# Kernel optimization log

Hardware: AMD Instinct MI355X
Metric: run time of the kernel (lower is better)

Reference implementation:

```python
import jax
import jax.numpy as jnp
from jax import lax

D_MODEL = 4096
BATCH = 2
SEQ = 4096
DEPTH = 2
DEC_BATCH = 8
DEC_SEQ = 16
PAST_LEN = 1024

CHUNK = 64
N_AB = (DEPTH + 1) // 2
N_C = DEPTH // 2
D_A = D_MODEL // 2
A_GROUPS = 8
A_GROUP_DIM = D_A // A_GROUPS
GMLP_CHUNK = 128
D_B = D_MODEL // 2
H_B = 16
DH_B = D_B // H_B
Q_BLOCK = 128
AB_IN = 2 * D_A + 3 * D_B + H_B
H_C = 8
DK_C = D_MODEL // (2 * H_C)
DV_C = D_MODEL // H_C
C_IN = 2 * H_C * DK_C + 2 * H_C * DV_C + 2 * H_C
D_FF = -(-8 * D_MODEL // (3 * 256)) * 256
EPS = 1e-6
FOX_FORGET_BIAS = 3.0
MLSTM_FORGET_BIAS = 3.0


def rmsnorm(x, g):
    x32 = x.astype(jnp.float32)
    y = x32 * lax.rsqrt(jnp.mean(x32 * x32, axis=-1, keepdims=True) + EPS)
    return (y * g.astype(jnp.float32)).astype(x.dtype)


def swiglu(h, w_gate, w_up, w_down):
    return (jax.nn.silu(h @ w_gate) * (h @ w_up)) @ w_down


def gmlp_spatial_gate(u, v, w_s, b):
    B, T, _ = u.shape
    L = min(T, GMLP_CHUNK)
    nc = T // L
    w = jnp.tril(w_s[:, :L, :L])
    vc = v.reshape(B, nc, L, A_GROUPS, A_GROUP_DIM)
    gate = jnp.einsum('grs,bcsgd->bcrgd', w, vc) + b[:, :L].T[None, None, :, :, None]
    return (u.reshape(B, nc, L, A_GROUPS, A_GROUP_DIM) * gate).reshape(B, T, D_A)


def fox_block(qb, cq, k, v, ck, qpos):
    s = jnp.einsum('bqhd,bkhd->bhqk', qb, k, preferred_element_type=jnp.float32) * (DH_B ** -0.5)
    s = s + cq[..., :, None] - ck[..., None, :]
    kpos = jnp.arange(k.shape[1])
    s = jnp.where(kpos[None, :] <= qpos[:, None], s, -jnp.inf)
    p = jax.nn.softmax(s, axis=-1)
    return jnp.einsum('bhqk,bkhd->bqhd', p.astype(v.dtype), v)


def ab_project(h, w_in, b_f):
    B, T, _ = h.shape
    cuts = [D_A, 2 * D_A, 2 * D_A + D_B, 2 * D_A + 2 * D_B, 2 * D_A + 3 * D_B]
    u, va, q, k, vb, f_pre = jnp.split(h @ w_in, cuts, axis=-1)
    logf = jax.nn.log_sigmoid(f_pre.astype(jnp.float32) + b_f.astype(jnp.float32))
    q = q.reshape(B, T, H_B, DH_B)
    k = k.reshape(B, T, H_B, DH_B)
    vb = vb.reshape(B, T, H_B, DH_B)
    return u, va, q, k, vb, logf


def ab_merge(a, o, w_out):
    B, T, _ = a.shape
    return jnp.concatenate([a.astype(o.dtype), o.reshape(B, T, D_B)], axis=-1) @ w_out


def ab_prompt(h, w_in, w_s, b_gm, b_f, w_out):
    B, T, _ = h.shape
    u, va, q, k, v, logf = ab_project(h, w_in, b_f)
    a = gmlp_spatial_gate(u, va, w_s, b_gm)
    ck = jnp.cumsum(logf, axis=1).transpose(0, 2, 1)

    def query_block(i):
        start = i * Q_BLOCK
        qb = lax.dynamic_slice_in_dim(q, start, Q_BLOCK, axis=1)
        cq = lax.dynamic_slice_in_dim(ck, start, Q_BLOCK, axis=2)
        return fox_block(qb, cq, k, v, ck, start + jnp.arange(Q_BLOCK))

    o = lax.map(query_block, jnp.arange(T // Q_BLOCK))
    o = jnp.moveaxis(o, 0, 1).reshape(B, T, H_B, DH_B)
    y = ab_merge(a, o, w_out).astype(h.dtype)
    return y, k, v, logf


def ab_sample(h, cache_k, cache_v, cache_logf, w_in, w_s, b_gm, b_f, w_out):
    B, S, _ = h.shape
    P = cache_k.shape[1]
    u, va, q, k, v, logf = ab_project(h, w_in, b_f)
    a = gmlp_spatial_gate(u, va, w_s, b_gm)
    k_all = jnp.concatenate([cache_k.astype(k.dtype), k], axis=1)
    v_all = jnp.concatenate([cache_v.astype(v.dtype), v], axis=1)
    lf_all = jnp.concatenate([cache_logf.astype(jnp.float32), logf], axis=1)
    ck = jnp.cumsum(lf_all, axis=1).transpose(0, 2, 1)
    o = fox_block(q, ck[:, :, P:], k_all, v_all, ck, P + jnp.arange(S))
    y = ab_merge(a, o, w_out).astype(h.dtype)
    return y, k, v, logf, va


def mlstm_chunk(carry, inp):
    c, n, m = carry
    q, k, v, ig, lf = inp
    L = q.shape[2]
    causal = jnp.tril(jnp.ones((L, L), dtype=bool))
    b = jnp.cumsum(lf, axis=-1)
    dlog = jnp.where(causal, b[..., :, None] - b[..., None, :] + ig[..., None, :], -jnp.inf)
    g = b + m[..., None]
    m_t = jnp.maximum(g, jnp.max(dlog, axis=-1))
    w_intra = jnp.exp(dlog - m_t[..., None])
    w_inter = jnp.exp(g - m_t)
    s = jnp.einsum('bhtd,bhsd->bhts', q, k) * w_intra
    num = jnp.einsum('bhts,bhsv->bhtv', s, v) + w_inter[..., None] * jnp.einsum('bhtd,bhdv->bhtv', q, c)
    den = jnp.sum(s, axis=-1) + w_inter * jnp.einsum('bhtd,bhd->bht', q, n)
    h = num / jnp.maximum(jnp.abs(den), jnp.exp(-m_t))[..., None]
    b_end = b[..., -1]
    to_end = b_end[..., None] - b + ig
    m_new = jnp.maximum(b_end + m, jnp.max(to_end, axis=-1))
    w_s = jnp.exp(to_end - m_new[..., None])
    w_c = jnp.exp(b_end + m - m_new)
    c_new = w_c[..., None, None] * c + jnp.einsum('bhsd,bhsv->bhdv', k * w_s[..., None], v)
    n_new = w_c[..., None] * n + jnp.einsum('bhs,bhsd->bhd', w_s, k)
    return (c_new, n_new, m_new), h


def mlstm_mixer(h, c0, n0, m0, w_in, b_i, b_f, g_norm, w_out):
    B, T, _ = h.shape
    cuts = [H_C * DK_C, 2 * H_C * DK_C, 2 * H_C * DK_C + H_C * DV_C,
            2 * H_C * DK_C + 2 * H_C * DV_C, 2 * H_C * DK_C + 2 * H_C * DV_C + H_C]
    q, k, v, o_pre, i_pre, f_pre = jnp.split(h @ w_in, cuts, axis=-1)
    q = q.reshape(B, T, H_C, DK_C).transpose(0, 2, 1, 3).astype(jnp.float32)
    k = k.reshape(B, T, H_C, DK_C).transpose(0, 2, 1, 3).astype(jnp.float32) * (DK_C ** -0.5)
    v = v.reshape(B, T, H_C, DV_C).transpose(0, 2, 1, 3).astype(jnp.float32)
    ig = (i_pre.astype(jnp.float32) + b_i.astype(jnp.float32)).transpose(0, 2, 1)
    lf = jax.nn.log_sigmoid(f_pre.astype(jnp.float32) + b_f.astype(jnp.float32)).transpose(0, 2, 1)
    L = min(T, CHUNK)
    nc = T // L

    def blocks(t):
        return jnp.moveaxis(t.reshape((B, H_C, nc, L) + t.shape[3:]), 2, 0)

    init = (c0.astype(jnp.float32), n0.astype(jnp.float32), m0.astype(jnp.float32))
    (c, n, m), hs = lax.scan(mlstm_chunk, init, (blocks(q), blocks(k), blocks(v), blocks(ig), blocks(lf)))
    hs = jnp.moveaxis(hs, 0, 2).reshape(B, H_C, T, DV_C).transpose(0, 2, 1, 3)
    hn = hs * lax.rsqrt(jnp.mean(hs * hs, axis=-1, keepdims=True) + EPS) * g_norm.astype(jnp.float32).reshape(H_C, DV_C)
    out = jax.nn.sigmoid(o_pre.astype(jnp.float32)) * hn.reshape(B, T, H_C * DV_C)
    y = out.astype(h.dtype) @ w_out
    return y, c, n, m


def setup_inputs(seed: int = 0) -> dict:
    key = jax.random.key(seed)
    ks = jax.random.split(key, 24)

    def nrm(k, shape, scale):
        return jax.random.normal(k, shape, jnp.float32) * scale

    return {
        'x_prompt': nrm(ks[0], (BATCH, SEQ, D_MODEL), 1.0),
        'x_sample': nrm(ks[1], (DEC_BATCH, DEC_SEQ, D_MODEL), 1.0),
        'cache_fox_k': nrm(ks[2], (N_AB, DEC_BATCH, PAST_LEN, H_B, DH_B), 1.0),
        'cache_fox_v': nrm(ks[3], (N_AB, DEC_BATCH, PAST_LEN, H_B, DH_B), 1.0),
        'cache_fox_logf': jax.nn.log_sigmoid(FOX_FORGET_BIAS + nrm(ks[4], (N_AB, DEC_BATCH, PAST_LEN, H_B), 1.0)),
        'state_mlstm_c': nrm(ks[5], (N_C, DEC_BATCH, H_C, DK_C, DV_C), 0.1),
        'state_mlstm_n': nrm(ks[6], (N_C, DEC_BATCH, H_C, DK_C), 0.1),
        'state_mlstm_m': nrm(ks[7], (N_C, DEC_BATCH, H_C), 1.0),
        'norm_mix': 1.0 + nrm(ks[8], (DEPTH, D_MODEL), 0.02),
        'norm_ffn': 1.0 + nrm(ks[9], (DEPTH, D_MODEL), 0.02),
        'norm_final': 1.0 + nrm(ks[10], (D_MODEL,), 0.02),
        'ab_w_in': nrm(ks[11], (N_AB, D_MODEL, AB_IN), D_MODEL ** -0.5),
        'ab_w_out': nrm(ks[12], (N_AB, D_A + D_B, D_MODEL), (D_A + D_B) ** -0.5),
        'gmlp_w_s': nrm(ks[13], (N_AB, A_GROUPS, GMLP_CHUNK, GMLP_CHUNK), GMLP_CHUNK ** -0.5),
        'gmlp_b': 1.0 + nrm(ks[14], (N_AB, A_GROUPS, GMLP_CHUNK), 0.02),
        'fox_b_f': FOX_FORGET_BIAS + nrm(ks[15], (N_AB, H_B), 0.1),
        'c_w_in': nrm(ks[16], (N_C, D_MODEL, C_IN), D_MODEL ** -0.5),
        'c_b_i': nrm(ks[17], (N_C, H_C), 0.1),
        'c_b_f': MLSTM_FORGET_BIAS + nrm(ks[18], (N_C, H_C), 0.1),
        'c_head_norm': 1.0 + nrm(ks[19], (N_C, H_C * DV_C), 0.02),
        'c_w_out': nrm(ks[20], (N_C, H_C * DV_C, D_MODEL), (H_C * DV_C) ** -0.5),
        'ffn_w_gate': nrm(ks[21], (DEPTH, D_MODEL, D_FF), D_MODEL ** -0.5),
        'ffn_w_up': nrm(ks[22], (DEPTH, D_MODEL, D_FF), D_MODEL ** -0.5),
        'ffn_w_down': nrm(ks[23], (DEPTH, D_FF, D_MODEL), D_FF ** -0.5),
    }


def reference(x_prompt, x_sample, cache_fox_k, cache_fox_v, cache_fox_logf, state_mlstm_c, state_mlstm_n,
              state_mlstm_m, norm_mix, norm_ffn, norm_final, ab_w_in, ab_w_out, gmlp_w_s, gmlp_b, fox_b_f,
              c_w_in, c_b_i, c_b_f, c_head_norm, c_w_out, ffn_w_gate, ffn_w_up, ffn_w_down):
    yp, ys = x_prompt, x_sample
    pk, pv, plf, pc, pn, pm = [], [], [], [], [], []
    sk, sv, slf, sgv, sc, sn, sm = [], [], [], [], [], [], []
    for layer in range(DEPTH):
        j = layer // 2
        hp = rmsnorm(yp, norm_mix[layer])
        hs = rmsnorm(ys, norm_mix[layer])
        if layer % 2 == 0:
            mp, k_p, v_p, lf_p = ab_prompt(hp, ab_w_in[j], gmlp_w_s[j], gmlp_b[j], fox_b_f[j], ab_w_out[j])
            ms, k_s, v_s, lf_s, gv_s = ab_sample(hs, cache_fox_k[j], cache_fox_v[j], cache_fox_logf[j],
                                                 ab_w_in[j], gmlp_w_s[j], gmlp_b[j], fox_b_f[j], ab_w_out[j])
            pk.append(k_p); pv.append(v_p); plf.append(lf_p)
            sk.append(k_s); sv.append(v_s); slf.append(lf_s); sgv.append(gv_s)
        else:
            bp = yp.shape[0]
            c0 = jnp.zeros((bp, H_C, DK_C, DV_C), jnp.float32)
            n0 = jnp.zeros((bp, H_C, DK_C), jnp.float32)
            m0 = jnp.zeros((bp, H_C), jnp.float32)
            mp, c_p, n_p, m_p = mlstm_mixer(hp, c0, n0, m0, c_w_in[j], c_b_i[j], c_b_f[j], c_head_norm[j], c_w_out[j])
            ms, c_s, n_s, m_s = mlstm_mixer(hs, state_mlstm_c[j], state_mlstm_n[j], state_mlstm_m[j],
                                            c_w_in[j], c_b_i[j], c_b_f[j], c_head_norm[j], c_w_out[j])
            pc.append(c_p); pn.append(n_p); pm.append(m_p)
            sc.append(c_s); sn.append(n_s); sm.append(m_s)
        yp = yp + mp
        ys = ys + ms
        yp = yp + swiglu(rmsnorm(yp, norm_ffn[layer]), ffn_w_gate[layer], ffn_w_up[layer], ffn_w_down[layer])
        ys = ys + swiglu(rmsnorm(ys, norm_ffn[layer]), ffn_w_gate[layer], ffn_w_up[layer], ffn_w_down[layer])
    yp = rmsnorm(yp, norm_final)
    ys = rmsnorm(ys, norm_final)
    return (yp, ys, jnp.stack(pk), jnp.stack(pv), jnp.stack(plf), jnp.stack(pc), jnp.stack(pn), jnp.stack(pm),
            jnp.stack(sk), jnp.stack(sv), jnp.stack(slf), jnp.stack(sgv), jnp.stack(sc), jnp.stack(sn), jnp.stack(sm))
```

## Files before the change

### kernel.hip

```cpp
#include <hip/hip_runtime.h>
#include <cstdio>
#include <cstdint>
namespace pg8 {
#define PG8_LAS __attribute__((address_space(3)))
typedef unsigned short bf16_t;
typedef short bf16x8 __attribute__((ext_vector_type(8)));
typedef float f32x4 __attribute__((ext_vector_type(4)));
typedef unsigned u32x4 __attribute__((ext_vector_type(4)));
constexpr int BM = 256, BK = 64, HALF = 128, HTB = HALF * BK * 2  , STAGE_BYTES = 8 * HTB, NXCD = 8, WGM = 8;

__host__ __device__ __forceinline__ int lds_byte(int r, int c) { const int st = (r >> 4) * 2 + (c >> 5), rr = r & 15, cc = c & 31, ob = rr * 64 + cc * 2; return st * 1024 + (ob ^ (((ob >> 9) & 1) << 5)); }
__host__ __device__ __forceinline__ void stage_rc(int b, int& R, int& C) { const int st = b / 1024, sb = b % 1024, swz = sb ^ (((sb >> 9) & 1) << 5); R = (st >> 1) * 16 + swz / 64; C = (st & 1) * 32 + (swz % 64) / 2; }
__host__ __device__ __forceinline__ int perm32(int rho) { const int n = rho >> 4, i = rho & 15; return 8 * (i >> 2) + 4 * n + (i & 3); }

struct Unit { int pm, pn, kt0, nkt, slab; };
struct Gemm { const bf16_t* A; const bf16_t* Bt; int M, N, K; };

struct StaticOrder {
    int nM, nN, nwg, G, c, ktiles;
    __host__ __device__ void init(int M, int N, int K, int G_, int c_) { nM = M / BM; nN = N / BM; nwg = nM * nN; G = G_; c = c_; ktiles = K / BK; }
    __host__ __device__ bool next(int i, Unit& u) const {
        const long L = (long)i * G + c; if (L >= nwg) return false;
        int wgid = (int)L; { const int q = nwg / NXCD, r = nwg % NXCD, xcd = wgid % NXCD, off = wgid / NXCD; wgid = (xcd < r ? xcd * (q + 1) : r * (q + 1) + (xcd - r) * q) + off; }
        const int nig = WGM * nN, gid = wgid / nig, fm = gid * WGM, gsz = (nM - fm) < WGM ? (nM - fm) : WGM;
// ... 695 lines not shown
        qpos[qt] = qpos0 + 16 * qt + fr; cq2[qt] = ck[qpos[qt]]; mrow[qt] = -1e30f; lrow[qt] = 0.f;
#pragma unroll
        for (int c = 0; c < 8; ++c) oacc[qt][c] = (f32x4){0.f, 0.f, 0.f, 0.f};
    }
    bf16x8 kreg[2], vreg[2];
    attn_load_tile<SAMPLE>(C, PROJ, b, h, ntiles - 1, kreg, vreg);
#define ATTN_STEP(IT, TBOFF) do { const int j = ntiles - 1 - (IT); LAS unsigned char* tb = lds + (TBOFF); \
_Pragma("unroll") \
        for (int i = 0; i < 2; ++i) { const int id = C.tid + 512 * i, r = id >> 4, ch = id & 15; \
            *(LAS bf16x8*)(tb + AT::KT + r * AT::TSTR + ch * 16) = kreg[i]; *(LAS bf16x8*)(tb + AT::VT + r * AT::TSTR + ch * 16) = vreg[i]; } \
        __syncthreads(); \
        if (j > 0) attn_load_tile<SAMPLE>(C, PROJ, b, h, j - 1, kreg, vreg); \
        const int key0 = 64 * j; \
        if (active && key0 <= qpos0 + 31) { \
        const bool need_mask = key0 + 63 > qpos0; \
        f32x4 s[2][4]; \
_Pragma("unroll") \
        for (int qt = 0; qt < 2; ++qt) \
_Pragma("unroll") \
            for (int kt = 0; kt < 4; ++kt) s[qt][kt] = (f32x4){0.f, 0.f, 0.f, 0.f}; \
_Pragma("unroll") \
        for (int kt = 0; kt < 4; ++kt) { \
_Pragma("unroll") \
            for (int kk = 0; kk < 4; ++kk) { const bf16x8 kf = *(const LAS bf16x8*)(tb + AT::KT + (16 * kt + fr) * AT::TSTR + (32 * kk + 8 * fq) * 2); \
_Pragma("unroll") \
                for (int qt = 0; qt < 2; ++qt) s[qt][kt] = __builtin_amdgcn_mfma_f32_16x16x32_bf16(kf, qf[qt][kk], s[qt][kt], 0, 0, 0); } \
            __builtin_amdgcn_sched_barrier(0); } \
_Pragma("unroll") \
        for (int kt = 0; kt < 4; ++kt) { const f32x4 cb = *(const LAS f32x4*)(ck + key0 + 16 * kt + 4 * fq); \
_Pragma("unroll") \
            for (int qt = 0; qt < 2; ++qt) \
_Pragma("unroll") \
                for (int r = 0; r < 4; ++r) s[qt][kt][r] = s[qt][kt][r] * AT::C2 + (cq2[qt] - cb[r]); } \
        if (need_mask) { \
_Pragma("unroll") \
            for (int kt = 0; kt < 4; ++kt) \
_Pragma("unroll") \
                for (int qt = 0; qt < 2; ++qt) \
_Pragma("unroll") \
                    for (int r = 0; r < 4; ++r) if (key0 + 16 * kt + 4 * fq + r > qpos[qt]) s[qt][kt][r] = -__builtin_inff(); } \
        bf16x8 pf[2][2]; \
_Pragma("unroll") \
        for (int qt = 0; qt < 2; ++qt) { \
            float tmax = s[qt][0][0]; \
_Pragma("unroll") \
            for (int kt = 0; kt < 4; ++kt) \
_Pragma("unroll") \
                for (int r = 0; r < 4; ++r) tmax = fmaxf(tmax, s[qt][kt][r]); \
            tmax = fmaxf(tmax, __shfl_xor(tmax, 16)); tmax = fmaxf(tmax, __shfl_xor(tmax, 32)); \
            if (__any(tmax > mrow[qt])) { \
                const float mn = fmaxf(mrow[qt], tmax), alpha = __builtin_amdgcn_exp2f(mrow[qt] - mn); mrow[qt] = mn; lrow[qt] *= alpha; \
_Pragma("unroll") \
                for (int c = 0; c < 8; ++c) oacc[qt][c] = oacc[qt][c] * alpha; } \
            const float mn = mrow[qt]; float psum = 0.f; \
_Pragma("unroll") \
            for (int kt = 0; kt < 4; ++kt) \
_Pragma("unroll") \
                for (int r = 0; r < 4; ++r) { const float p = __builtin_amdgcn_exp2f(s[qt][kt][r] - mn); psum += p; s[qt][kt][r] = p; } \
            lrow[qt] += psum; \
            pf[qt][0] = pack8f(s[qt][0], s[qt][1]); pf[qt][1] = pack8f(s[qt][2], s[qt][3]); \
        } \
_Pragma("unroll") \
        for (int ks = 0; ks < 2; ++ks) \
_Pragma("unroll") \
            for (int c = 0; c < 8; ++c) { LAS unsigned char* vb = tb + AT::VT + (32 * ks + 4 * fq + ((C.lane & 15) >> 2)) * AT::TSTR + (16 * c + 4 * (C.lane & 3)) * 2; \
                const bf16x8 vf = cat44(tr16(vb), tr16(vb + 16 * AT::TSTR)); \
_Pragma("unroll") \
                for (int qt = 0; qt < 2; ++qt) oacc[qt][c] = __builtin_amdgcn_mfma_f32_16x16x32_bf16(vf, pf[qt][ks], oacc[qt][c], 0, 0, 0); \
                if (c & 1) __builtin_amdgcn_sched_barrier(0); } \
            } \
    } while (0)
    for (int it = 0; it < ntiles; it += 2) { ATTN_STEP(it, 0); if (it + 1 < ntiles) ATTN_STEP(it + 1, AT::TBUF); }
#undef ATTN_STEP
    __syncthreads();
    if (active) {
#pragma unroll
        for (int qt = 0; qt < (SAMPLE ? 1 : 2); ++qt) { float lt = lrow[qt]; lt += __shfl_xor(lt, 16); lt += __shfl_xor(lt, 32); const float inv = 1.0f / lt;
            bf16_t* op = MIX + (size_t)(qrow0 + 16 * qt + fr) * D + DA + h * DHB + 4 * fq;
#pragma unroll
            for (int c = 0; c < 8; ++c) { const f32x4 o = oacc[qt][c] * inv; u32x2 w; w.x = cvt_pk_bf16(o[0], o[1]); w.y = cvt_pk_bf16(o[2], o[3]); *(u32x2*)(op + 16 * c) = w; } }
    }
}

namespace GM { constexpr int WT = 0, WSTR = 272, VA = 34816, VSTR = 544; }
__device__ __forceinline__ void gmlp_unit(const Ctx& C, LAS unsigned char* lds, const bf16_t* __restrict__ PROJ, bf16_t* __restrict__ MIX, int rowbase, int nrows, int g) {
    using namespace P;
    __syncthreads();
    { const float* Wg = C.in[I_GWS] + (size_t)g * 128 * 128; const int r = C.tid >> 2, c0 = (C.tid & 3) * 32;
#pragma unroll
        for (int q = 0; q < 4; ++q) { const int c = c0 + 8 * q; f32x4 a = *(const f32x4*)(Wg + r * 128 + c), bb = *(const f32x4*)(Wg + r * 128 + c + 4);
#pragma unroll
            for (int e = 0; e < 4; ++e) { if (c + e > r) a[e] = 0.f; if (c + 4 + e > r) bb[e] = 0.f; }
            *(LAS bf16x8*)(lds + GM::WT + r * GM::WSTR + c * 2) = pack8f(a, bb); } }
#pragma unroll
    for (int i = 0; i < 8; ++i) { const int id = C.tid + 512 * i, s = id >> 5, ch = id & 31; bf16x8 v = (bf16x8){0, 0, 0, 0, 0, 0, 0, 0};
        if (s < nrows) v = *(const bf16x8*)(PROJ + (size_t)(rowbase + s) * AB_N + DA + g * 256 + 8 * ch);
        *(LAS bf16x8*)(lds + GM::VA + s * GM::VSTR + ch * 16) = v; }
    __syncthreads();
    if (16 * C.wave < nrows) {
        const int fr = C.lane & 15, fq = C.lane >> 4, w = C.wave; const int nk = (16 * w + 15) / 32 + 1;
        f32x4 acc[16];
#pragma unroll
        for (int nt = 0; nt < 16; ++nt) acc[nt] = (f32x4){0.f, 0.f, 0.f, 0.f};
        for (int kk = 0; kk < nk; ++kk) { const bf16x8 wf = *(const LAS bf16x8*)(lds + GM::WT + (16 * w + fr) * GM::WSTR + (32 * kk + 8 * fq) * 2);
            LAS unsigned char* vb = lds + GM::VA + (32 * kk + 8 * fq + ((C.lane & 15) >> 2)) * GM::VSTR + 4 * (C.lane & 3) * 2;
#pragma unroll
            for (int nt = 0; nt < 16; ++nt) { const bf16x8 af = cat44(tr16(vb + nt * 32), tr16(vb + nt * 32 + 4 * GM::VSTR)); acc[nt] = __builtin_amdgcn_mfma_f32_16x16x32_bf16(af, wf, acc[nt], 0, 0, 0); } }
        const int row = rowbase + 16 * w + fr; const float bias = C.in[I_GB][g * 128 + 16 * w + fr];
        const bf16_t* up = PROJ + (size_t)row * AB_N + g * 256 + 4 * fq; bf16_t* op = MIX + (size_t)row * D + g * 256 + 4 * fq;
#pragma unroll
        for (int nt = 0; nt < 16; ++nt) { const u32x2 uu = *(const u32x2*)(up + 16 * nt);
            const float u0 = __uint_as_float(uu.x << 16), u1 = __uint_as_float(uu.x & 0xffff0000u), u2 = __uint_as_float(uu.y << 16), u3 = __uint_as_float(uu.y & 0xffff0000u);
            u32x2 wv; wv.x = cvt_pk_bf16(u0 * (acc[nt][0] + bias), u1 * (acc[nt][1] + bias)); wv.y = cvt_pk_bf16(u2 * (acc[nt][2] + bias), u3 * (acc[nt][3] + bias));
            *(u32x2*)(op + 16 * nt) = wv; }
    }
}

__device__ __forceinline__ unsigned cvt_pk_bf16_cv(float lo, float hi) { typedef __bf16 bf2_t __attribute__((ext_vector_type(2))); typedef float f2_t __attribute__((ext_vector_type(2))); const f2_t v = {lo, hi}; return __builtin_bit_cast(unsigned, __builtin_convertvector(v, bf2_t)); }
__device__ __forceinline__ bf16_t f2bf_rne(float f) { const unsigned u = __float_as_uint(f); return (bf16_t)((u + 0x7fffu + ((u >> 16) & 1u)) >> 16); }
#ifndef ML_T
#define ML_T(k)
#endif
namespace ML {
constexpr int QT = 0, QSTR = 528, KT = 33792, VT = 67584, VSTR = 112, VW = 74752, CIT = 81920, GA = 107264;
constexpr float KSCALE = 0.0625f, LOG2E = 1.4426950408889634f;
}
template <bool SAMPLE>
__device__ __forceinline__ void mlstm_unit(const Ctx& C, LAS unsigned char* lds, const bf16_t* __restrict__ PROJ, const float* __restrict__ GATES, bf16_t* __restrict__ HS, int b, int h, int sl, const f32x4* __restrict__ GS, const bf16x8* __restrict__ PB) {
    using namespace P;
    const int fr = C.lane & 15, fq = C.lane >> 4, w = C.wave, tt = w & 3, vt = w >> 2, qsub = (C.lane & 15) >> 2, psub = C.lane & 3;
    constexpr int NCH = SAMPLE ? 1 : SEQ / 64, LV = SAMPLE ? DEC_S : 64;
    const int rowbase = SAMPLE ? NP + b * DEC_S : b * SEQ;
    const int bh = b * HC + h;
    LAS float* ga = (LAS float*)(lds + ML::GA);
    f32x4 Cacc[2][3]; float mprev = 0.f;
#pragma unroll
    for (int dt = 0; dt < 2; ++dt)
#pragma unroll
        for (int v2 = 0; v2 < 3; ++v2) Cacc[dt][v2] = (f32x4){0.f, 0.f, 0.f, 0.f};
    if (SAMPLE) {
        const float* c0 = C.in[I_SC] + (size_t)bh * DKC * DVC; const float* n0 = C.in[I_SN] + (size_t)bh * DKC;
#pragma unroll
        for (int dt = 0; dt < 2; ++dt) {
#pragma unroll
            for (int v2 = 0; v2 < 2; ++v2)
#pragma unroll
                for (int r = 0; r < 4; ++r) Cacc[dt][v2][r] = c0[(size_t)(32 * w + 16 * dt + 4 * fq + r) * DVC + sl * 32 + 16 * v2 + fr];
#pragma unroll
            for (int r = 0; r < 4; ++r) Cacc[dt][2][r] = fr == 0 ? n0[32 * w + 16 * dt + 4 * fq + r] : 0.f; }
        mprev = C.in[I_SM][bh];
    }
    __syncthreads();
#define ML_WRITE_CIT() do { _Pragma("unroll") for (int dt = 0; dt < 2; ++dt) _Pragma("unroll") for (int v2 = 0; v2 < 3; ++v2) { \
        u32x2 w_; w_.x = cvt_pk_bf16_cv(Cacc[dt][v2][0], Cacc[dt][v2][1]); w_.y = cvt_pk_bf16_cv(Cacc[dt][v2][2], Cacc[dt][v2][3]); \
        *(LAS u32x2*)(lds + ML::CIT + (16 * v2 + fr) * ML::QSTR + (32 * w + 16 * dt + 4 * fq) * 2) = w_; } } while (0)
    ML_WRITE_CIT();
    bf16x8 qreg[4], kreg[4], vreg, pSn[2]; float lfv, igv; f32x4 gsn;
#define ML_LOAD_CHUNK(c) do { \
_Pragma("unroll") \
        for (int i = 0; i < 4; ++i) { const int id = C.tid + 512 * i, r = id >> 5, ch = id & 31; \
            if (r < LV) { const bf16_t* p = PROJ + (size_t)(rowbase + 64 * (c) + r) * C_N + h * DKC + 8 * ch; qreg[i] = *(const bf16x8*)p; kreg[i] = *(const bf16x8*)(p + 2048); } \
            else { qreg[i] = (bf16x8){0, 0, 0, 0, 0, 0, 0, 0}; kreg[i] = (bf16x8){0, 0, 0, 0, 0, 0, 0, 0}; } } \
        { const int r = (C.tid & 255) >> 2, ch = C.tid & 3; \
            if (r < LV) vreg = *(const bf16x8*)(PROJ + (size_t)(rowbase + 64 * (c) + r) * C_N + 4096 + h * DVC + sl * 32 + 8 * ch); else vreg = (bf16x8){0, 0, 0, 0, 0, 0, 0, 0}; } \
        if constexpr (SAMPLE) { if (C.lane < LV) { const float* gp = GATES + (size_t)(rowbase + 64 * (c) + C.lane) * 16; igv = gp[h]; lfv = gp[8 + h]; } else { igv = -__builtin_inff(); lfv = 0.f; } } \
        else { gsn = GS[(size_t)bh * SEQ + 64 * (c) + C.lane]; const bf16x8* pp = PB + ((size_t)(bh * 64 + (c)) * 4 + tt) * 128 + C.lane; pSn[0] = pp[0]; pSn[1] = pp[64]; } \
    } while (0)
    ML_LOAD_CHUNK(0);
    for (int c = 0; c < NCH; ++c) {
        ML_T(0);
        float bcs, av, cm; bf16x8 pS0, pS1;
        if constexpr (SAMPLE) {
            bcs = lfv;
#pragma unroll
            for (int o = 1; o < 64; o <<= 1) { const float y = __shfl_up(bcs, o); if (C.lane >= o) bcs += y; }
            av = igv - bcs; cm = av;
#pragma unroll
            for (int o = 1; o < 64; o <<= 1) { const float y = __shfl_up(cm, o); if (C.lane >= o) cm = fmaxf(cm, y); }
        } else { bcs = gsn[0]; av = gsn[1]; cm = gsn[2]; pS0 = pSn[0]; pS1 = pSn[1]; }
        const float Mt = fmaxf(mprev, cm), Mend = __shfl(Mt, 63), bend = __shfl(bcs, 63);
        const float wsv = __builtin_amdgcn_exp2f((av - Mend) * ML::LOG2E), wc = __builtin_amdgcn_exp2f((mprev - Mend) * ML::LOG2E);
#pragma unroll
        for (int i = 0; i < 4; ++i) { const int id = C.tid + 512 * i, r = id >> 5, ch = id & 31;
            *(LAS bf16x8*)(lds + ML::QT + r * ML::QSTR + ch * 16) = qreg[i]; *(LAS bf16x8*)(lds + ML::KT + r * ML::QSTR + ch * 16) = kreg[i]; }
        { const int r = C.tid < 256 ? (C.tid >> 2) : ((C.tid - 256) >> 1) & 63; const float sc = __shfl(wsv, r) * ML::KSCALE;
            if (C.tid < 256) { const int ch = C.tid & 3; *(LAS bf16x8*)(lds + ML::VT + r * ML::VSTR + ch * 16) = vreg;
                const u32x4 vv = __builtin_bit_cast(u32x4, vreg); u32x4 o;
#pragma unroll
                for (int e = 0; e < 4; ++e) o[e] = cvt_pk_bf16(__uint_as_float(vv[e] << 16) * sc, __uint_as_float(vv[e] & 0xffff0000u) * sc);
                *(LAS u32x4*)(lds + ML::VW + r * ML::VSTR + ch * 16) = o; }
            else if (C.tid < 384) { const int hf = C.tid & 1;
                u32x4 o1 = {0u, 0u, 0u, 0u}, o2 = {0u, 0u, 0u, 0u}; if (hf == 0) { o1.x = 0x3F80u; o2.x = cvt_pk_bf16(sc, 0.f); }
                *(LAS u32x4*)(lds + ML::VT + r * ML::VSTR + 64 + hf * 16) = o1; *(LAS u32x4*)(lds + ML::VW + r * ML::VSTR + 64 + hf * 16) = o2; } }
        if (SAMPLE && w == 0) { ga[C.lane] = av; ga[64 + C.lane] = wsv; }
        __syncthreads();
        ML_T(1);
        if (c + 1 < NCH) ML_LOAD_CHUNK(c + 1);
        {
// ... 113 lines not shown
        float ss = 0.f;
#pragma unroll
        for (int e = 0; e < 8; ++e) ss += v[e] * v[e];
        ss = wave_sum(ss);
        const float r = 1.0f / sqrtf(ss * (1.0f / 512.0f) + P::EPS);
        float y[8];
#pragma unroll
        for (int e = 0; e < 8; ++e) { const float sg = __builtin_amdgcn_rcpf(1.0f + __builtin_amdgcn_exp2f(-1.4426950408889634f * o[e])); y[e] = sg * v[e] * r * (e < 4 ? g0[e] : g1[e - 4]); }
        u32x4 w; w.x = cvt_pk_bf16(y[0], y[1]); w.y = cvt_pk_bf16(y[2], y[3]); w.z = cvt_pk_bf16(y[4], y[5]); w.w = cvt_pk_bf16(y[6], y[7]); mo[64 * hh] = w; }
}

struct Args { const float* in[P::N_IN]; float* out; unsigned char* ws; };

__global__ void __launch_bounds__(512, 2) fwd(Args args) {
    using namespace P;
    extern __shared__ __attribute__((aligned(16))) unsigned char lds_raw[];
    LAS unsigned char* lds = (LAS unsigned char*)lds_raw;
    Ctx C;
    C.in = args.in;
    C.out = args.out; C.ws = args.ws;
    C.tid = threadIdx.x; C.lane = C.tid & 63; C.wave = __builtin_amdgcn_readfirstlane(C.tid >> 6);
    C.G = gridDim.x; C.gw = blockIdx.x * 8 + C.wave; C.ngw = C.G * 8;
    volatile LAS unsigned* MISC = (volatile LAS unsigned*)(lds + MISC_OFF);
    for (int u = C.tid; u < (LDS_BYTES - MISC_OFF) / 4; u += 512) ((LAS unsigned*)(lds + MISC_OFF))[u] = 0u;
    __syncthreads();
    unsigned* ctl = (unsigned*)(C.ws + WS_CTL);
    XcdBarrier bar = xcd_barrier_post(ctl + CW_BAR, MISC + 8);

#define Yb ((bf16_t*)(args.ws + P::WS_H))
#define SSQ(i) ((float*)(args.ws + P::WS_CTL + P::CTL_SSQ) + (i) * P::MP)
#define PROJ ((bf16_t*)(args.ws + P::WS_PROJ))
#define MIX ((bf16_t*)(args.ws + P::WS_MIX))
#define Gb ((bf16_t*)(args.ws + P::WS_G))
#define HS ((bf16_t*)(args.ws + P::WS_G))
#define GATES ((float*)(args.ws + P::WS_GATES))
#define SLAB ((float*)(args.ws + P::WS_SLAB))
    const int bid = (int)blockIdx.x;
#define TS(n)
#define PHASE_BEGIN() do { int t_ = threadIdx.x; asm volatile("" : "+v"(t_)); C.tid = t_; C.lane = t_ & 63; } while (0)

    PHASE_BEGIN();
    {
        { Bg<CvL0> bg; bg.next = C.gw; bg.cur = -1; bg_drain(C, bg); }
        LAS float* scr = (LAS float*)(lds + C.wave * 16384);
        if ((C.gw & 15) == 0 && (C.gw >> 4) < 128) { const int it = C.gw >> 4;
            if (it < 64) transpose_item(C.in[I_ABWIN], AB_LD, D, 64 * it, AB_N, 16, (bf16_t*)(C.ws + WS_WABF), 0, scr, C.lane, C.in[I_NMIX]);
            else transpose_item(C.in[I_CWIN], C_LD, D, 64 * (it - 64), C_N, 16, (bf16_t*)(C.ws + WS_WCIF), 0, scr, C.lane, C.in[I_NMIX] + D); }
        for (int m = C.gw; m < M; m += C.ngw) {
            const float* xr = m < NP ? C.in[I_XP] + (size_t)m * D : C.in[I_XS] + (size_t)(m - NP) * D;
            xrow_to_bf16(xr, Yb + (size_t)m * D, SSQ(0) + m, C.lane);
        }
    }
    xcd_barrier(bar);

    PHASE_BEGIN();
    {
        const bf16_t* Wf = (const bf16_t*)(C.ws + WS_WABF);
        for (int t = bid; t < M / 16; t += C.G) {
            const int row0 = 16 * t; const f32x4 part = gate_tile_part(Yb, Wf, row0, 512 * C.wave, C.lane);
            ((LAS f32x4*)lds)[C.wave * 64 + C.lane] = part;
            __syncthreads();
            if (C.wave == 0) { f32x4 acc = ((LAS f32x4*)lds)[C.lane];
#pragma unroll
                for (int w = 1; w < 8; ++w) acc = acc + ((LAS f32x4*)lds)[w * 64 + C.lane];
                const int n = C.lane & 15, g4 = 4 * (C.lane >> 4); const float bf = C.in[I_FBF][n];
#pragma unroll
                for (int r = 0; r < 4; ++r) { const int row = row0 + g4 + r; const float lf = log_sigmoid_f(acc[r] * rstd_of(SSQ(0)[row]) + bf);
                    if (row < NP) C.out[O_PLF + (size_t)row * HB + n] = lf; else C.out[O_SLF + (size_t)(row - NP) * HB + n] = lf; } }
            __syncthreads();
        }
        pg8::Gemm g{Yb, (const bf16_t*)(C.ws + WS_WABIN), MP, AB_N, D}; SplitOrder S; S.init(AB_N, D, 6, C.G, bid);
        EpiAbIn E{PROJ, C.out, SLAB, SSQ(0)};
        pg8::gemm_phase<EpiAbIn, SplitOrder, true, true>(lds, g, S, E);
    }
    xcd_barrier(bar);
    PHASE_BEGIN();
    combine_inproj<true>(C, SLAB, PROJ, SSQ(0));
    xcd_barrier(bar);

    PHASE_BEGIN();
    {
        for (int u = bid; u < 256; u += C.G) {
            const int bh = u >> 3, s = u & 7, b = bh >> 4, h = bh & 15;
            attn_prepare_ck<false>(C, lds, b, h);
            attn_qblock<false>(C, lds, PROJ, MIX, b, h, s);
            attn_qblock<false>(C, lds, PROJ, MIX, b, h, 15 - s);
            __syncthreads();
        }
        TS(21);
        PHASE_BEGIN();
        for (int u = bid; u < DEC_B * HB; u += C.G) {
            const int b = u >> 4, h = u & 15;
            attn_prepare_ck<true>(C, lds, b, h);
            attn_qblock<true>(C, lds, PROJ, MIX, b, h, 0);
            __syncthreads();
        }
        TS(22);
        PHASE_BEGIN();
        if (C.G == 256) {
            if (bid < 128) gmlp_unit(C, lds, PROJ, MIX, (bid >> 3) * 128, 128, bid & 7);
            else { for (int i = 0; i < 3; ++i) { const int u = 128 + 3 * (bid - 128) + i; gmlp_unit(C, lds, PROJ, MIX, (u >> 3) * 128, 128, u & 7); }
                if (bid >= 192) { const int u = bid - 192; gmlp_unit(C, lds, PROJ, MIX, NP + (u >> 3) * DEC_S, DEC_S, u & 7); } }
        } else {
            for (int u = bid; u < 512 + 64; u += C.G) {
                if (u < 512) gmlp_unit(C, lds, PROJ, MIX, (u >> 3) * 128, 128, u & 7);
                else gmlp_unit(C, lds, PROJ, MIX, NP + ((u - 512) >> 3) * DEC_S, DEC_S, (u - 512) & 7);
            }
        }
    }
    xcd_barrier(bar);

    PHASE_BEGIN();
    {
        pg8::Gemm g{MIX, (const bf16_t*)(C.ws + WS_WABOUT), MP, D, D}; SplitOrder S; S.init(D, D, 16, C.G, bid);
        EpiResid E{Yb, SLAB, SSQ(1)};
        pg8::gemm_phase<EpiResid, SplitOrder, true, true>(lds, g, S, E);
    }
    xcd_barrier(bar);
    PHASE_BEGIN();
    for (int r = bid; r < NS; r += C.G) sample_row_wg<false>(C, lds, SLAB, r, C.in[I_XS] + (size_t)r * D, Yb + (size_t)(NP + r) * D, SSQ(1) + NP + r, nullptr, nullptr);
    xcd_barrier(bar);
    PHASE_BEGIN();
    {
        pg8::Gemm g{Yb, (const bf16_t*)(C.ws + WS_WGU0), MP, 2 * DFF, D}; SplitOrder S; S.init(2 * DFF, D, 3, C.G, bid);
        EpiSwiGLU E{Gb, SLAB, SSQ(1)};
        pg8::gemm_phase<EpiSwiGLU, SplitOrder, true, true>(lds, g, S, E);
    }
    xcd_barrier(bar);
    PHASE_BEGIN();
    combine_swiglu(C, SLAB, Gb, SSQ(1));
    xcd_barrier(bar);
    PHASE_BEGIN();
    {
        pg8::Gemm g{Gb, (const bf16_t*)(C.ws + WS_WDN0), MP, D, DFF}; SplitOrder S; S.init(D, DFF, 16, C.G, bid);
        EpiResid E{Yb, SLAB, SSQ(2)};
        pg8::gemm_phase<EpiResid, SplitOrder, true, true>(lds, g, S, E);
    }
    xcd_barrier(bar);
    PHASE_BEGIN();
    for (int r = bid; r < NS; r += C.G) sample_row_wg<false>(C, lds, SLAB, r, nullptr, Yb + (size_t)(NP + r) * D, SSQ(2) + NP + r, nullptr, nullptr);
    xcd_barrier(bar);
    PHASE_BEGIN();
    {
        const bf16_t* Wif = (const bf16_t*)(C.ws + WS_WCIF);
        for (int t = bid; t < M / 16; t += C.G) {
            const int row0 = 16 * t; const f32x4 part = gate_tile_part(Yb, Wif, row0, 512 * C.wave, C.lane);
            ((LAS f32x4*)lds)[C.wave * 64 + C.lane] = part;
            __syncthreads();
            if (C.wave == 0) { f32x4 acc = ((LAS f32x4*)lds)[C.lane];
#pragma unroll
                for (int w = 1; w < 8; ++w) acc = acc + ((LAS f32x4*)lds)[w * 64 + C.lane];
                const int n = C.lane & 15, g4 = 4 * (C.lane >> 4); const float bb = n < 8 ? C.in[I_CBI][n] : C.in[I_CBF][n - 8];
#pragma unroll
                for (int r = 0; r < 4; ++r) { const float z = acc[r] * rstd_of(SSQ(2)[row0 + g4 + r]) + bb; GATES[(size_t)(row0 + g4 + r) * 16 + n] = n < 8 ? z : log_sigmoid_f(z); } }
            __syncthreads();
        }
        pg8::Gemm g{Yb, (const bf16_t*)(C.ws + WS_WCIN), MP, C_N, D}; SplitOrder S; S.init(C_N, D, 5, C.G, bid);
        EpiBf16Plain E{PROJ, C_N, SLAB, SSQ(2)};
        pg8::gemm_phase<EpiBf16Plain, SplitOrder, true, true>(lds, g, S, E);
    }
    xcd_barrier(bar);
    PHASE_BEGIN();
    combine_inproj<false>(C, SLAB, PROJ, SSQ(2));
    for (int u = bid; u < BATCH * HC * 64; u += C.G) mlstm_prepass(C, PROJ, GATES, (f32x4*)(C.ws + WS_GS), (bf16x8*)(C.ws + WS_PB), u >> 6, u & 63);
    xcd_barrier(bar);
    PHASE_BEGIN();
    {
        for (int u = bid; u < BATCH * HC * 16; u += C.G) mlstm_unit<false>(C, lds, PROJ, GATES, HS, u >> 7, (u >> 4) & 7, u & 15, (const f32x4*)(C.ws + WS_GS), (const bf16x8*)(C.ws + WS_PB));
        TS(23);
        PHASE_BEGIN();
        for (int u = bid; u < DEC_B * HC * 16; u += C.G) mlstm_unit<true>(C, lds, PROJ, GATES, HS, u >> 7, (u >> 4) & 7, u & 15, nullptr, nullptr);
    }
    xcd_barrier(bar);
    PHASE_BEGIN();
    for (int m = C.gw; m < M; m += C.ngw) mlstm_headnorm_row(HS + (size_t)m * D, PROJ + (size_t)m * C_N + 8192, C.in[I_CHN], MIX + (size_t)m * D, C.lane);
    xcd_barrier(bar);
    PHASE_BEGIN();
    {
        pg8::Gemm g{MIX, (const bf16_t*)(C.ws + WS_WCOUT), MP, D, D}; SplitOrder S; S.init(D, D, 16, C.G, bid);
        EpiResid E{Yb, SLAB, SSQ(3)};
        pg8::gemm_phase<EpiResid, SplitOrder, true, true>(lds, g, S, E);
    }
    xcd_barrier(bar);
    PHASE_BEGIN();
// ... 51 lines not shown
```

Baseline: 6.477 ms.

## Pipeline sample attention KV loads, batch gMLP units with prefetch, prewarm cache lines

Adds a dedicated sample-attention routine that streams the fp32 KV cache through a three-slot register ring. Global loads for later tiles are issued while the current tile is computed from LDS. The gMLP phase on 256-block grids now runs four units per block for blocks 128 and up, prefetching the next unit's weights and inputs into registers. Blocks below 128 no longer do gMLP work, which rebalances load. Prompt attention units also issue throwaway loads of the KV cache to warm it for the later sample phase, at the cost of higher register pressure and extra memory traffic.

```diff
diff --git a/kernel.hip b/kernel.hip
--- a/kernel.hip
+++ b/kernel.hip
@@ -801,6 +801,85 @@
     }
 }
 
+__device__ __forceinline__ void attn_sample_unit(const Ctx& C, LAS unsigned char* lds, const bf16_t* __restrict__ PROJ, bf16_t* __restrict__ MIX, int b, int h) {
+    using namespace P;
+    const int fr = C.lane & 15, fq = C.lane >> 4;
+    const bool active = C.wave == 0;
+    const int qrow0 = NP + b * DEC_S;
+    LAS float* ck = (LAS float*)(lds + AT::CK);
+    bf16x8 qf[4]; f32x4 oacc[8];
+#pragma unroll
+    for (int kk = 0; kk < 4; ++kk) qf[kk] = *(const bf16x8*)(PROJ + (size_t)(qrow0 + fr) * AB_N + 2 * 2048 + h * DHB + 32 * kk + 8 * fq);
+    const int qpos = PAST + fr; const float cq2 = ck[qpos]; float mrow = -1e30f, lrow = 0.f;
+#pragma unroll
+    for (int c = 0; c < 8; ++c) oacc[c] = (f32x4){0.f, 0.f, 0.f, 0.f};
+    f32x4 rk[3][2][2], rv[3][2][2];
+#define AS_LOAD(slot, j) do { \
+_Pragma("unroll") \
+        for (int i = 0; i < 2; ++i) { const int id = C.tid + 512 * i, r = id >> 4, ch = id & 15; const size_t o = (((size_t)b * PAST + 64 * (j) + r) * HB + h) * DHB + 8 * ch; \
+            const float* kp = C.in[I_CK] + o; const float* vp = C.in[I_CV] + o; \
+            rk[slot][i][0] = *(const f32x4*)kp; rk[slot][i][1] = *(const f32x4*)(kp + 4); rv[slot][i][0] = *(const f32x4*)vp; rv[slot][i][1] = *(const f32x4*)(vp + 4); } } while (0)
+#define AS_COMPUTE(tb, key0, MASK) do { if (active) { \
+        f32x4 s[4]; \
+_Pragma("unroll") \
+        for (int kt = 0; kt < 4; ++kt) { s[kt] = (f32x4){0.f, 0.f, 0.f, 0.f}; \
+_Pragma("unroll") \
+            for (int kk = 0; kk < 4; ++kk) { const bf16x8 kf = *(const LAS bf16x8*)((tb) + AT::KT + (16 * kt + fr) * AT::TSTR + (32 * kk + 8 * fq) * 2); \
+                s[kt] = __builtin_amdgcn_mfma_f32_16x16x32_bf16(kf, qf[kk], s[kt], 0, 0, 0); } } \
+_Pragma("unroll") \
+        for (int kt = 0; kt < 4; ++kt) { const f32x4 cb = *(const LAS f32x4*)(ck + (key0) + 16 * kt + 4 * fq); \
+_Pragma("unroll") \
+            for (int r = 0; r < 4; ++r) { s[kt][r] = s[kt][r] * AT::C2 + (cq2 - cb[r]); if (MASK) { if ((key0) + 16 * kt + 4 * fq + r > qpos) s[kt][r] = -__builtin_inff(); } } } \
+        float tmax = s[0][0]; \
+_Pragma("unroll") \
+        for (int kt = 0; kt < 4; ++kt) \
+_Pragma("unroll") \
+            for (int r = 0; r < 4; ++r) tmax = fmaxf(tmax, s[kt][r]); \
+        tmax = fmaxf(tmax, __shfl_xor(tmax, 16)); tmax = fmaxf(tmax, __shfl_xor(tmax, 32)); \
+        if (__any(tmax > mrow)) { const float mn_ = fmaxf(mrow, tmax), alpha = __builtin_amdgcn_exp2f(mrow - mn_); mrow = mn_; lrow *= alpha; \
+_Pragma("unroll") \
+            for (int c = 0; c < 8; ++c) oacc[c] = oacc[c] * alpha; } \
+        float psum = 0.f; \
+_Pragma("unroll") \
+        for (int kt = 0; kt < 4; ++kt) \
+_Pragma("unroll") \
+            for (int r = 0; r < 4; ++r) { const float p = __builtin_amdgcn_exp2f(s[kt][r] - mrow); psum += p; s[kt][r] = p; } \
+        lrow += psum; \
+        const bf16x8 pf0 = pack8f(s[0], s[1]), pf1 = pack8f(s[2], s[3]); \
+_Pragma("unroll") \
+        for (int ks = 0; ks < 2; ++ks) \
+_Pragma("unroll") \
+            for (int c = 0; c < 8; ++c) { LAS unsigned char* vb = (tb) + AT::VT + (32 * ks + 4 * fq + ((C.lane & 15) >> 2)) * AT::TSTR + (16 * c + 4 * (C.lane & 3)) * 2; \
+                const bf16x8 vf = cat44(tr16(vb), tr16(vb + 16 * AT::TSTR)); \
+                oacc[c] = __builtin_amdgcn_mfma_f32_16x16x32_bf16(vf, ks ? pf1 : pf0, oacc[c], 0, 0, 0); } } } while (0)
+#define AS_STEP(it, slot) do { const int j = 16 - (it); LAS unsigned char* tb = lds + ((it) & 1) * AT::TBUF; \
+_Pragma("unroll") \
+        for (int i = 0; i < 2; ++i) { const int id = C.tid + 512 * i, r = id >> 4, ch = id & 15; \
+            *(LAS bf16x8*)(tb + AT::KT + r * AT::TSTR + ch * 16) = pack8f(rk[slot][i][0], rk[slot][i][1]); *(LAS bf16x8*)(tb + AT::VT + r * AT::TSTR + ch * 16) = pack8f(rv[slot][i][0], rv[slot][i][1]); } \
+        __syncthreads(); \
+        if (j >= 3) AS_LOAD(slot, j - 3); \
+        AS_COMPUTE(tb, 64 * j, false); } while (0)
+    AS_LOAD(0, 15); AS_LOAD(1, 14); AS_LOAD(2, 13);
+    {
+        LAS unsigned char* tb = lds;
+#pragma unroll
+        for (int i = 0; i < 2; ++i) { const int id = C.tid + 512 * i, r = id >> 4, ch = id & 15; bf16x8 kv = (bf16x8){0, 0, 0, 0, 0, 0, 0, 0}, vv = kv;
+            if (r < DEC_S) { const bf16_t* p = PROJ + (size_t)(NP + b * DEC_S + r) * AB_N + h * DHB + 8 * ch; kv = *(const bf16x8*)(p + 3 * 2048); vv = *(const bf16x8*)(p + 4 * 2048); }
+            *(LAS bf16x8*)(tb + AT::KT + r * AT::TSTR + ch * 16) = kv; *(LAS bf16x8*)(tb + AT::VT + r * AT::TSTR + ch * 16) = vv; }
+        __syncthreads();
+        AS_COMPUTE(tb, 64 * 16, true);
+    }
+    for (int base = 1; base <= 16; base += 3) { AS_STEP(base, 0); if (base + 1 <= 16) AS_STEP(base + 1, 1); if (base + 2 <= 16) AS_STEP(base + 2, 2); }
+#undef AS_LOAD
+#undef AS_COMPUTE
+#undef AS_STEP
+    __syncthreads();
+    if (active) { float lt = lrow; lt += __shfl_xor(lt, 16); lt += __shfl_xor(lt, 32); const float inv = 1.0f / lt;
+        bf16_t* op = MIX + (size_t)(qrow0 + fr) * D + DA + h * DHB + 4 * fq;
+#pragma unroll
+        for (int c = 0; c < 8; ++c) { const f32x4 o = oacc[c] * inv; u32x2 w; w.x = cvt_pk_bf16(o[0], o[1]); w.y = cvt_pk_bf16(o[2], o[3]); *(u32x2*)(op + 16 * c) = w; } }
+}
+
 namespace GM { constexpr int WT = 0, WSTR = 272, VA = 34816, VSTR = 544; }
 __device__ __forceinline__ void gmlp_unit(const Ctx& C, LAS unsigned char* lds, const bf16_t* __restrict__ PROJ, bf16_t* __restrict__ MIX, int rowbase, int nrows, int g) {
     using namespace P;
@@ -833,6 +912,49 @@
             u32x2 wv; wv.x = cvt_pk_bf16(u0 * (acc[nt][0] + bias), u1 * (acc[nt][1] + bias)); wv.y = cvt_pk_bf16(u2 * (acc[nt][2] + bias), u3 * (acc[nt][3] + bias));
             *(u32x2*)(op + 16 * nt) = wv; }
     }
+}
+
+__device__ __forceinline__ void gmlp_units(const Ctx& C, LAS unsigned char* lds, const bf16_t* __restrict__ PROJ, bf16_t* __restrict__ MIX, int u0, int n) {
+    using namespace P;
+    const int fr = C.lane & 15, fq = C.lane >> 4, w = C.wave, nk = (16 * w + 15) / 32 + 1, wr_ = C.tid >> 2, wc0 = (C.tid & 3) * 32;
+    f32x4 wa[4], wb[4]; bf16x8 va[8];
+#define GM_LOAD(u) do { const int g_ = (u) & 7, rb_ = ((u) >> 3) * 128; const float* Wg = C.in[I_GWS] + (size_t)g_ * 128 * 128 + wr_ * 128 + wc0; \
+_Pragma("unroll") \
+        for (int q = 0; q < 4; ++q) { wa[q] = *(const f32x4*)(Wg + 8 * q); wb[q] = *(const f32x4*)(Wg + 8 * q + 4); } \
+_Pragma("unroll") \
+        for (int i = 0; i < 8; ++i) { const int id = C.tid + 512 * i, s_ = id >> 5, ch = id & 31; va[i] = *(const bf16x8*)(PROJ + (size_t)(rb_ + s_) * AB_N + DA + g_ * 256 + 8 * ch); } } while (0)
+    GM_LOAD(u0);
+    for (int k = 0; k < n; ++k) {
+        const int u = u0 + k, g = u & 7, rowbase = (u >> 3) * 128;
+        __syncthreads();
+#pragma unroll
+        for (int q = 0; q < 4; ++q) { const int c = wc0 + 8 * q; f32x4 a = wa[q], bb = wb[q];
+#pragma unroll
+            for (int e = 0; e < 4; ++e) { if (c + e > wr_) a[e] = 0.f; if (c + 4 + e > wr_) bb[e] = 0.f; }
+            *(LAS bf16x8*)(lds + GM::WT + wr_ * GM::WSTR + c * 2) = pack8f(a, bb); }
+#pragma unroll
+        for (int i = 0; i < 8; ++i) { const int id = C.tid + 512 * i, s_ = id >> 5, ch = id & 31; *(LAS bf16x8*)(lds + GM::VA + s_ * GM::VSTR + ch * 16) = va[i]; }
+        __syncthreads();
+        if (k + 1 < n) GM_LOAD(u + 1);
+        const int row = rowbase + 16 * w + fr; const float bias = C.in[I_GB][g * 128 + 16 * w + fr];
+        const bf16_t* up = PROJ + (size_t)row * AB_N + g * 256 + 4 * fq; bf16_t* op = MIX + (size_t)row * D + g * 256 + 4 * fq;
+        u32x2 uu[16];
+#pragma unroll
+        for (int nt = 0; nt < 16; ++nt) uu[nt] = *(const u32x2*)(up + 16 * nt);
+        f32x4 acc[16];
+#pragma unroll
+        for (int nt = 0; nt < 16; ++nt) acc[nt] = (f32x4){0.f, 0.f, 0.f, 0.f};
+        for (int kk = 0; kk < nk; ++kk) { const bf16x8 wf = *(const LAS bf16x8*)(lds + GM::WT + (16 * w + fr) * GM::WSTR + (32 * kk + 8 * fq) * 2);
+            LAS unsigned char* vb = lds + GM::VA + (32 * kk + 8 * fq + ((C.lane & 15) >> 2)) * GM::VSTR + 4 * (C.lane & 3) * 2;
+#pragma unroll
+            for (int nt = 0; nt < 16; ++nt) { const bf16x8 af = cat44(tr16(vb + nt * 32), tr16(vb + nt * 32 + 4 * GM::VSTR)); acc[nt] = __builtin_amdgcn_mfma_f32_16x16x32_bf16(af, wf, acc[nt], 0, 0, 0); } }
+#pragma unroll
+        for (int nt = 0; nt < 16; ++nt) { const u32x2 q_ = uu[nt];
+            const float u0_ = __uint_as_float(q_.x << 16), u1 = __uint_as_float(q_.x & 0xffff0000u), u2 = __uint_as_float(q_.y << 16), u3 = __uint_as_float(q_.y & 0xffff0000u);
+            u32x2 wv; wv.x = cvt_pk_bf16(u0_ * (acc[nt][0] + bias), u1 * (acc[nt][1] + bias)); wv.y = cvt_pk_bf16(u2 * (acc[nt][2] + bias), u3 * (acc[nt][3] + bias));
+            *(u32x2*)(op + 16 * nt) = wv; }
+    }
+#undef GM_LOAD
 }
 
 __device__ __forceinline__ unsigned cvt_pk_bf16_cv(float lo, float hi) { typedef __bf16 bf2_t __attribute__((ext_vector_type(2))); typedef float f2_t __attribute__((ext_vector_type(2))); const f2_t v = {lo, hi}; return __builtin_bit_cast(unsigned, __builtin_convertvector(v, bf2_t)); }
@@ -1112,7 +1234,13 @@
     {
         for (int u = bid; u < 256; u += C.G) {
             const int bh = u >> 3, s = u & 7, b = bh >> 4, h = bh & 15;
+            float td[8];
+            if (C.G == 256) {
+#pragma unroll
+                for (int q = 0; q < 8; ++q) { const char* tp = (const char*)C.in[(q & 4) ? I_CV : I_CK] + ((size_t)(C.gw * 4 + (q & 3)) * 64 + C.lane) * 128;
+                    asm volatile("global_load_dword %0, %1, off" : "=v"(td[q]) : "v"(tp) : "memory"); } }
             attn_prepare_ck<false>(C, lds, b, h);
+            if (C.G == 256) asm volatile("s_waitcnt vmcnt(0)" : "+v"(td[0]), "+v"(td[1]), "+v"(td[2]), "+v"(td[3]), "+v"(td[4]), "+v"(td[5]), "+v"(td[6]), "+v"(td[7]) :: "memory");
             attn_qblock<false>(C, lds, PROJ, MIX, b, h, s);
             attn_qblock<false>(C, lds, PROJ, MIX, b, h, 15 - s);
             __syncthreads();
@@ -1122,14 +1250,13 @@
         for (int u = bid; u < DEC_B * HB; u += C.G) {
             const int b = u >> 4, h = u & 15;
             attn_prepare_ck<true>(C, lds, b, h);
-            attn_qblock<true>(C, lds, PROJ, MIX, b, h, 0);
+            attn_sample_unit(C, lds, PROJ, MIX, b, h);
             __syncthreads();
         }
         TS(22);
         PHASE_BEGIN();
         if (C.G == 256) {
-            if (bid < 128) gmlp_unit(C, lds, PROJ, MIX, (bid >> 3) * 128, 128, bid & 7);
-            else { for (int i = 0; i < 3; ++i) { const int u = 128 + 3 * (bid - 128) + i; gmlp_unit(C, lds, PROJ, MIX, (u >> 3) * 128, 128, u & 7); }
+            if (bid >= 128) { gmlp_units(C, lds, PROJ, MIX, 4 * (bid - 128), 4);
                 if (bid >= 192) { const int u = bid - 192; gmlp_unit(C, lds, PROJ, MIX, NP + (u >> 3) * DEC_S, DEC_S, u & 7); } }
         } else {
             for (int u = bid; u < 512 + 64; u += C.G) {
```

New measurement: 6.480 ms (median of 2 runs). Within noise of the previous version (+0.0%).
